# Optimization experiments

Measured on AMD Instinct MI355X. Metric: run time of the kernel, lower is better.

## Reference

```python
"""Two layers of a hybrid parallel-branch backbone for a flow-matching generator over latent tokens.

Inputs:
  x      (BATCH, SEQ, D_MODEL)    noisy latent tokens (flattened grid, row = t // GRID_W, col = t % GRID_W)
  c      (BATCH, D_MODEL)         per-sample conditioning vector (timestep + pooled condition)
  ctx    (BATCH, CTX_LEN, D_MODEL) context tokens, an un-noised prefix processed by the same layers
  c_ctx  (D_MODEL,)               learned constant conditioning vector for context tokens
  per-layer weights stacked over DEPTH.
Output:
  (BATCH, SEQ, D_MODEL) latent stream after DEPTH layers.

Each layer: sandwich RMSNorm with adaLN shift/scale/gate, one combined input projection feeding two
parallel token mixers (windowed GQA with sink logits, differential attention), each widened with a SiLU
gate path, projected to D_MODEL, merged by per-channel sigmoid gates, then one output projection.
"""
import math
import jax, jax.numpy as jnp
from jax import lax
import numpy as np

D_MODEL = 2048
BATCH = 2
SEQ = 8192
DEPTH = 2

GRID_W = 64
CTX_LEN = 256
HEAD_DIM = 128
A_Q_HEADS = D_MODEL // HEAD_DIM
A_KV_HEADS = A_Q_HEADS // 4
A_GROUP = A_Q_HEADS // A_KV_HEADS
WINDOW = 128
BLOCK = 128
B_QK_DIM = HEAD_DIM
B_V_DIM = 2 * B_QK_DIM
B_HEADS = D_MODEL // B_V_DIM
A_WIDTH = A_Q_HEADS * HEAD_DIM
A_KV_WIDTH = A_KV_HEADS * HEAD_DIM
B_QK_WIDTH = B_HEADS * 2 * B_QK_DIM
B_WIDTH = B_HEADS * B_V_DIM
KV_SPLITS = (A_KV_WIDTH, A_KV_WIDTH, B_QK_WIDTH, B_WIDTH)
Q_SPLITS = (A_WIDTH, A_WIDTH, B_QK_WIDTH, B_WIDTH, D_MODEL, D_MODEL)
KV_COLS = sum(KV_SPLITS)
Q_COLS = sum(Q_SPLITS)
IN_COLS = KV_COLS + Q_COLS
ROPE_THETA = 10000.0
EPS = 1e-6
NEG = -1e30
ADA_STD = 0.5


def rmsnorm(x, g):
    xf = x.astype(jnp.float32)
    y = xf * lax.rsqrt(jnp.mean(xf * xf, axis=-1, keepdims=True) + EPS)
    return (y * g.astype(jnp.float32)).astype(x.dtype)


def split_cols(p, sizes):
    idx = np.cumsum(sizes)[:-1].tolist()
    return jnp.split(p, idx, axis=-1)


def axial_rope_tables(n_lat):
    rows = n_lat // GRID_W
    r = jnp.repeat(jnp.arange(rows, dtype=jnp.float32), GRID_W)
    col = jnp.tile(jnp.arange(GRID_W, dtype=jnp.float32), rows)
    n_freq = HEAD_DIM // 4
    inv = ROPE_THETA ** (-jnp.arange(n_freq, dtype=jnp.float32) / n_freq)
    ang = jnp.concatenate([r[:, None] * inv, col[:, None] * inv], axis=-1)
    return jnp.cos(ang), jnp.sin(ang)


def apply_rope(x, cos, sin):
    half = x.shape[-1] // 2
    x1, x2 = x[..., :half], x[..., half:]
    c = cos[None, :, None, :].astype(x.dtype)
    s = sin[None, :, None, :].astype(x.dtype)
    return jnp.concatenate([x1 * c - x2 * s, x2 * c + x1 * s], axis=-1)


def adaln(cvec, w, b):
    m = jax.nn.silu(cvec) @ w + b
    return jnp.split(m, 3, axis=-1)


def window_gqa_latent(q, k, v, k_ctx, v_ctx, sink):
    B, S = q.shape[0], q.shape[1]
    C = k_ctx.shape[1]
    nb = S // BLOCK
    scale = HEAD_DIM ** -0.5
    qb = q.reshape(B, nb, BLOCK, A_KV_HEADS, A_GROUP, HEAD_DIM) * scale
    pad = ((0, 0), (BLOCK, BLOCK), (0, 0), (0, 0))
    kb = jnp.pad(k, pad).reshape(B, nb + 2, BLOCK, A_KV_HEADS, HEAD_DIM)
    vb = jnp.pad(v, pad).reshape(B, nb + 2, BLOCK, A_KV_HEADS, HEAD_DIM)
    kw = jnp.concatenate([kb[:, :-2], kb[:, 1:-1], kb[:, 2:]], axis=2)
    vw = jnp.concatenate([vb[:, :-2], vb[:, 1:-1], vb[:, 2:]], axis=2)
    s_loc = jnp.einsum('bnqhgd,bnkhd->bnhgqk', qb, kw).astype(jnp.float32)
    blk = jnp.arange(nb)[:, None, None]
    qpos = blk * BLOCK + jnp.arange(BLOCK)[None, :, None]
    kpos = (blk - 1) * BLOCK + jnp.arange(3 * BLOCK)[None, None, :]
    valid = (kpos >= 0) & (kpos < S) & (jnp.abs(qpos - kpos) <= WINDOW)
    s_loc = jnp.where(valid[None, :, None, None], s_loc, NEG)
    s_ctx = jnp.einsum('bnqhgd,bchd->bnhgqc', qb, k_ctx).astype(jnp.float32)
    s_sink = jnp.broadcast_to(sink.astype(jnp.float32).reshape(1, 1, A_KV_HEADS, A_GROUP, 1, 1),
                              s_ctx.shape[:-1] + (1,))
    p = jax.nn.softmax(jnp.concatenate([s_loc, s_ctx, s_sink], axis=-1), axis=-1)
    p_loc = p[..., :3 * BLOCK].astype(v.dtype)
    p_ctx = p[..., 3 * BLOCK:3 * BLOCK + C].astype(v.dtype)
    o = (jnp.einsum('bnhgqk,bnkhd->bnqhgd', p_loc, vw)
         + jnp.einsum('bnhgqc,bchd->bnqhgd', p_ctx, v_ctx))
    return o.reshape(B, S, A_WIDTH)


def window_gqa_context(q, k, v, sink):
    B, C = q.shape[0], q.shape[1]
    qg = q.reshape(B, C, A_KV_HEADS, A_GROUP, HEAD_DIM) * (HEAD_DIM ** -0.5)
    s = jnp.einsum('bqhgd,bkhd->bhgqk', qg, k).astype(jnp.float32)
    s_sink = jnp.broadcast_to(sink.astype(jnp.float32).reshape(1, A_KV_HEADS, A_GROUP, 1, 1),
                              s.shape[:-1] + (1,))
    p = jax.nn.softmax(jnp.concatenate([s, s_sink], axis=-1), axis=-1)[..., :C].astype(v.dtype)
    o = jnp.einsum('bhgqk,bkhd->bqhgd', p, v)
    return o.reshape(B, C, A_WIDTH)


def diff_attn_latent(q, k_all, v_all, lam):
    B, S = q.shape[0], q.shape[1]
    nb = S // BLOCK
    qb = jnp.moveaxis(q.reshape(B, nb, BLOCK, B_HEADS, 2, B_QK_DIM) * (B_QK_DIM ** -0.5), 1, 0)

    def one_block(qblk):
        s = jnp.einsum('bqhmd,bkhmd->bhmqk', qblk, k_all).astype(jnp.float32)
        p = jax.nn.softmax(s, axis=-1)
        pd = (p[:, :, 0] - lam * p[:, :, 1]).astype(v_all.dtype)
        return jnp.einsum('bhqk,bkhe->bqhe', pd, v_all)

    o = lax.map(one_block, qb)
    return jnp.moveaxis(o, 0, 1).reshape(B, S, B_HEADS, B_V_DIM)


def diff_attn_context(q, k, v, lam):
    s = jnp.einsum('bqhmd,bkhmd->bhmqk', q * (B_QK_DIM ** -0.5), k).astype(jnp.float32)
    p = jax.nn.softmax(s, axis=-1)
    pd = (p[:, :, 0] - lam * p[:, :, 1]).astype(v.dtype)
    return jnp.einsum('bhqk,bkhe->bqhe', pd, v)


def diff_output(o, g_sub, lam_init):
    B, L = o.shape[0], o.shape[1]
    return (rmsnorm(o, g_sub) * (1.0 - lam_init)).reshape(B, L, B_WIDTH)


def branch_merge(o_a, z_a, o_b, z_b, g_a, g_b, wpa, wpb, wo):
    y_a = (o_a * jax.nn.silu(z_a)) @ wpa
    y_b = (o_b * jax.nn.silu(z_b)) @ wpb
    return (jax.nn.sigmoid(g_a) * y_a + jax.nn.sigmoid(g_b) * y_b) @ wo


def setup_inputs(seed: int = 0) -> dict:
    key = jax.random.key(seed)
    ks = jax.random.split(key, 16)
    f32 = jnp.float32
    D = D_MODEL
    nrm = lambda k, shape, s: jax.random.normal(k, shape, f32) * s
    return {
        "x": nrm(ks[0], (BATCH, SEQ, D), 1.0),
        "c": nrm(ks[1], (BATCH, D), 1.0),
        "ctx": nrm(ks[2], (BATCH, CTX_LEN, D), 1.0),
        "c_ctx": nrm(ks[3], (D,), 1.0),
        "w_ada": nrm(ks[4], (DEPTH, D, 3 * D), ADA_STD * D ** -0.5),
        "b_ada": nrm(ks[5], (DEPTH, 3 * D), 0.01),
        "g_pre": 1.0 + nrm(ks[6], (DEPTH, D), 0.02),
        "g_post": 1.0 + nrm(ks[7], (DEPTH, D), 0.02),
        "w_in": nrm(ks[8], (DEPTH, D, IN_COLS), D ** -0.5),
        "sink": nrm(ks[9], (DEPTH, A_Q_HEADS), 1.0),
        "lam_qk": nrm(ks[10], (DEPTH, 4, B_QK_DIM), 0.1),
        "g_subln": 1.0 + nrm(ks[11], (DEPTH, B_V_DIM), 0.02),
        "w_proj_a": nrm(ks[12], (DEPTH, A_WIDTH, D), A_WIDTH ** -0.5),
        "w_proj_b": nrm(ks[13], (DEPTH, B_WIDTH, D), B_WIDTH ** -0.5),
        "w_out": nrm(ks[14], (DEPTH, D, D), D ** -0.5),
    }


def reference(x, c, ctx, c_ctx, w_ada, b_ada, g_pre, g_post, w_in, sink, lam_qk, g_subln,
              w_proj_a, w_proj_b, w_out):
    B, S = x.shape[0], x.shape[1]
    C = ctx.shape[1]
    cos, sin = axial_rope_tables(S)
    for l in range(DEPTH):
        last = l == DEPTH - 1
        lam_init = 0.8 - 0.6 * math.exp(-0.3 * l)
        lq1, lk1, lq2, lk2 = [t.astype(jnp.float32) for t in lam_qk[l]]
        lam = jnp.exp(jnp.sum(lq1 * lk1)) - jnp.exp(jnp.sum(lq2 * lk2)) + lam_init

        sh_x, sc_x, gt_x = adaln(c, w_ada[l], b_ada[l])
        sh_c, sc_c, gt_c = adaln(c_ctx, w_ada[l], b_ada[l])
        hx = rmsnorm(x, g_pre[l]) * (1.0 + sc_x[:, None]) + sh_x[:, None]
        hc = rmsnorm(ctx, g_pre[l]) * (1.0 + sc_c) + sh_c

        px = hx @ w_in[l]
        k_a, v_a, k_b, v_b = split_cols(px[..., :KV_COLS], KV_SPLITS)
        q_a, z_a, q_b, z_b, g_a, g_b = split_cols(px[..., KV_COLS:], Q_SPLITS)
        q_a = apply_rope(q_a.reshape(B, S, A_Q_HEADS, HEAD_DIM), cos, sin)
        k_a = apply_rope(k_a.reshape(B, S, A_KV_HEADS, HEAD_DIM), cos, sin)
        v_a = v_a.reshape(B, S, A_KV_HEADS, HEAD_DIM)
        q_b = apply_rope(q_b.reshape(B, S, 2 * B_HEADS, B_QK_DIM), cos, sin).reshape(B, S, B_HEADS, 2, B_QK_DIM)
        k_b = apply_rope(k_b.reshape(B, S, 2 * B_HEADS, B_QK_DIM), cos, sin).reshape(B, S, B_HEADS, 2, B_QK_DIM)
        v_b = v_b.reshape(B, S, B_HEADS, B_V_DIM)

        pc_kv = hc @ w_in[l][:, :KV_COLS]
        kc_a, vc_a, kc_b, vc_b = split_cols(pc_kv, KV_SPLITS)
        kc_a = kc_a.reshape(B, C, A_KV_HEADS, HEAD_DIM)
        vc_a = vc_a.reshape(B, C, A_KV_HEADS, HEAD_DIM)
        kc_b = kc_b.reshape(B, C, B_HEADS, 2, B_QK_DIM)
        vc_b = vc_b.reshape(B, C, B_HEADS, B_V_DIM)

        o_a = window_gqa_latent(q_a, k_a, v_a, kc_a, vc_a, sink[l])
        k_all = jnp.concatenate([kc_b, k_b], axis=1)
        v_all = jnp.concatenate([vc_b, v_b], axis=1)
        o_b = diff_output(diff_attn_latent(q_b, k_all, v_all, lam), g_subln[l], lam_init)
        out_x = branch_merge(o_a, z_a, o_b, z_b, g_a, g_b, w_proj_a[l], w_proj_b[l], w_out[l])

        if not last:
            pc_q = hc @ w_in[l][:, KV_COLS:]
            qc_a, zc_a, qc_b, zc_b, gc_a, gc_b = split_cols(pc_q, Q_SPLITS)
            oc_a = window_gqa_context(qc_a.reshape(B, C, A_Q_HEADS, HEAD_DIM), kc_a, vc_a, sink[l])
            oc_b = diff_output(diff_attn_context(qc_b.reshape(B, C, B_HEADS, 2, B_QK_DIM), kc_b, vc_b, lam),
                               g_subln[l], lam_init)
            out_c = branch_merge(oc_a, zc_a, oc_b, zc_b, gc_a, gc_b, w_proj_a[l], w_proj_b[l], w_out[l])
            ctx = ctx + gt_c * rmsnorm(out_c, g_post[l])

        x = x + gt_x[:, None] * rmsnorm(out_x, g_post[l])
    return x
```

## Files before the change

kernel.hip:

```cpp
#include <hip/hip_runtime.h>
#include <hip/hip_bf16.h>
#include <hip/hip_cooperative_groups.h>
#include <cstdio>
#include <cstdint>
#include <cmath>
namespace cg = cooperative_groups;

constexpr int DM = 2048, NB = 2, SEQ = 8192, DEPTH = 2, CTX = 256;
constexpr int RPB = CTX + SEQ;
constexpr int MROWS = NB * RPB;
constexpr int INC = 17408;
constexpr int C_KA = 0, C_VA = 512, C_KB = 1024, C_VB = 3072, C_QA = 5120, C_ZA = 7168, C_QB = 9216, C_ZB = 11264, C_GA = 13312, C_GB = 15360;
constexpr float EPS = 1e-6f;

namespace pg8 {
#define PG8_LAS __attribute__((address_space(3)))
typedef unsigned short bf16_t;
typedef short bf16x8 __attribute__((ext_vector_type(8)));
typedef float f32x4 __attribute__((ext_vector_type(4)));
typedef unsigned u32x4 __attribute__((ext_vector_type(4)));
constexpr int BM = 256, BK = 64, HALF = 128, HTB = HALF * BK * 2  , STAGE_BYTES = 8 * HTB, NXCD = 8, WGM = 8;

__host__ __device__ __forceinline__ int lds_byte(int r, int c) { const int st = (r >> 4) * 2 + (c >> 5), rr = r & 15, cc = c & 31, ob = rr * 64 + cc * 2; return st * 1024 + (ob ^ (((ob >> 9) & 1) << 5)); }
__host__ __device__ __forceinline__ void stage_rc(int b, int& R, int& C) { const int st = b / 1024, sb = b % 1024, swz = sb ^ (((sb >> 9) & 1) << 5); R = (st >> 1) * 16 + swz / 64; C = (st & 1) * 32 + (swz % 64) / 2; }
// ... 260 lines not shown
    pmax = fmaxf(__uint_as_float(rr[0]), __uint_as_float(rr[1])); }
  if (__builtin_expect(__all(pmax - m_reg <= THR / SCALE), 1)) { mn = m_reg; alpha = 1.f; }
  else { mn = fmaxf(m_reg, pmax); alpha = __builtin_amdgcn_exp2f((m_reg - mn) * C); m_reg = mn; }
  float mnC = -mn * C;
  for (int r = 0; r < 16; ++r) p0[r] = fmaf(p0[r], C, mnC); for (int r = 0; r < 16; ++r) p1[r] = fmaf(p1[r], C, mnC);
  for (int r = 0; r < 16; ++r) p0[r] = __builtin_amdgcn_exp2f(p0[r]);
}
__device__ __forceinline__ void finishSM(f32x16& p0, f32x16& p1, float alpha, float& l_reg, bf16x8& pa0, bf16x8& pa1, bf16x8& pa2, bf16x8& pa3) {
  for (int r = 0; r < 16; ++r) p1[r] = __builtin_amdgcn_exp2f(p1[r]);
  float ps = 0; for (int r = 0; r < 16; ++r) ps += p0[r]; for (int r = 0; r < 16; ++r) ps += p1[r];
  { auto rr = __builtin_amdgcn_permlane32_swap(__float_as_uint(ps), __float_as_uint(ps), false, false);
    ps = __uint_as_float(rr[0]) + __uint_as_float(rr[1]); }
  l_reg = l_reg * alpha + ps;
#define PK4(P, BASE, OUT) do { unsigned a0 = cvtpk(P[BASE + 0], P[BASE + 1]), a1 = cvtpk(P[BASE + 2], P[BASE + 3]);   \
    unsigned b0 = cvtpk(P[BASE + 4], P[BASE + 5]), b1 = cvtpk(P[BASE + 6], P[BASE + 7]);                              \
    auto r0 = __builtin_amdgcn_permlane32_swap(a0, b0, false, false); auto r1 = __builtin_amdgcn_permlane32_swap(a1, b1, false, false); \
    u32x4 w = {r0[0], r1[0], r0[1], r1[1]}; OUT = *reinterpret_cast<bf16x8*>(&w); } while (0)
  PK4(p0, 0, pa0); PK4(p0, 8, pa1); PK4(p1, 0, pa2); PK4(p1, 8, pa3);
#undef PK4
}
__device__ __forceinline__ void qkt(f32x16& p0, f32x16& p1, const bf16* Ks, const bf16x8* qr, int r32, int hi) {
  p0 = f32x16{}; p1 = f32x16{};
  for (int d0 = 0; d0 < 8; ++d0) { int cb = (d0 * 16 + hi * 8) * 2;
    bf16x8 b0 = *reinterpret_cast<const bf16x8*>((const char*)Ks + KSWZ(r32, cb));
    bf16x8 b1 = *reinterpret_cast<const bf16x8*>((const char*)Ks + KSWZ(32 + r32, cb));
    p0 = __builtin_amdgcn_mfma_f32_32x32x16_bf16(b0, qr[d0], p0, 0, 0, 0);
    p1 = __builtin_amdgcn_mfma_f32_32x32x16_bf16(b1, qr[d0], p1, 0, 0, 0); }
}
__device__ __forceinline__ int v_st(int k, int c) { const int kk = (k & ~0xC) | ((k & 4) << 1) | ((k & 8) >> 1); return ((kk >> 3) * 4 + (c >> 5)) * 512 + ((kk & 7) * 32 + (c & 31)) * 2; }
__device__ __forceinline__ int v_rd_base(int lane) { return ((lane & 3) << 3) | (((lane >> 2) & 3) << 6) | (((lane >> 4) & 1) << 5) | (((lane >> 5) & 1) << 8); }
constexpr int v_rd_off(int d0, int ks, int half) { return d0 * 512 + ks * 4096 + half * 2048; }
template <int OFF> __device__ __forceinline__ s16x4 tr_read(int vb) {
  s16x4 r; asm volatile("ds_read_b64_tr_b16 %0, %1 offset:%2" : "=&v"(r) : "v"(vb), "i"(OFF) : "memory"); return r;
}
template <int D0> __device__ __forceinline__ void pv_one(f32x16& od, int vb, bf16x8 pa0, bf16x8 pa1, bf16x8 pa2, bf16x8 pa3) {
  const s16x4 l0 = tr_read<v_rd_off(D0, 0, 0)>(vb), h0 = tr_read<v_rd_off(D0, 0, 1)>(vb), l1 = tr_read<v_rd_off(D0, 1, 0)>(vb), h1 = tr_read<v_rd_off(D0, 1, 1)>(vb);
  const s16x4 l2 = tr_read<v_rd_off(D0, 2, 0)>(vb), h2 = tr_read<v_rd_off(D0, 2, 1)>(vb), l3 = tr_read<v_rd_off(D0, 3, 0)>(vb), h3 = tr_read<v_rd_off(D0, 3, 1)>(vb);
  asm volatile("s_waitcnt lgkmcnt(0)" ::: "memory"); SBAR();
#define PK(L, H) (bf16x8){L[0], L[1], L[2], L[3], H[0], H[1], H[2], H[3]}
  od = __builtin_amdgcn_mfma_f32_32x32x16_bf16(pa0, PK(l0, h0), od, 0, 0, 0);
  od = __builtin_amdgcn_mfma_f32_32x32x16_bf16(pa1, PK(l1, h1), od, 0, 0, 0);
  od = __builtin_amdgcn_mfma_f32_32x32x16_bf16(pa2, PK(l2, h2), od, 0, 0, 0);
  od = __builtin_amdgcn_mfma_f32_32x32x16_bf16(pa3, PK(l3, h3), od, 0, 0, 0);
#undef PK
}
__device__ __forceinline__ void pv_d0(f32x16* o, int vb, bf16x8 pa0, bf16x8 pa1, bf16x8 pa2, bf16x8 pa3) {
  pv_one<0>(o[0], vb, pa0, pa1, pa2, pa3); pv_one<1>(o[1], vb, pa0, pa1, pa2, pa3); pv_one<2>(o[2], vb, pa0, pa1, pa2, pa3); pv_one<3>(o[3], vb, pa0, pa1, pa2, pa3);
}

__device__ __forceinline__ void band_mask(f32x16& p0, f32x16& p1, int dq  , int hi) {
#pragma unroll
  for (int r = 0; r < 16; ++r) { const int d = dq - crow(r, hi);
    if ((unsigned)(d + 128) > 256u) p0[r] = -1e30f;
    if ((unsigned)(d + 96) > 256u) p1[r] = -1e30f; }
}
template <bool MASK>
__device__ __forceinline__ void attn_body(const bf16* __restrict__ Qb, const bf16* __restrict__ Kh, const bf16* __restrict__ Vh,
                                          bf16* __restrict__ Ob, int NT, int NCT, int lo, int qpos0, float sinkl2, char* lds) {
  using St = Stage<bf16>;
  int tid_ = threadIdx.x; asm volatile("" : "+v"(tid_));
  const int tid = tid_, wid = tid >> 6, lane = tid & 63, r32 = lane & 31, hi = lane >> 5;
  bf16* V_lds = (bf16*)lds; bf16* K_lds = (bf16*)(lds + 2 * SHM_V);
  float* ws = (float*)(lds + 2 * SHM_V + 2 * SHM_K) + wid * 64; float* li_l = ws; float* al_l = ws + 32;
  float m_reg = -1e30f, l_reg = 0; f32x16 o[4] = {}; bf16x8 qr[8];
  const bf16* Qw = Qb + (long)(wid * QBLK + r32) * LDQ + hi * 8;
#pragma unroll
  for (int d0 = 0; d0 < 8; ++d0) qr[d0] = St::ld8(Qw + d0 * 16);
  const int sr = tid >> 4, sc = (tid & 15) * 8, vst0 = v_st(sr, sc), vst1 = v_st(32 + sr, sc);
  const int vb0 = (int)(uintptr_t)V_lds + v_rd_base(lane);
  const int qi = qpos0 + wid * QBLK + r32;
  struct { typename St::T vs0, vs1, ks0, ks1; } sr_[SDEPTH];
#define TROW(j) (64 * (j) + ((j) >= NCT ? lo : 0))
#define SLOAD(i, k0) do { const long k0_ = (k0); sr_[i].vs0 = St::ld8(&Vh[(k0_ + sr) * LDK + sc]); sr_[i].vs1 = St::ld8(&Vh[(k0_ + 32 + sr) * LDK + sc]); \
    sr_[i].ks0 = St::ld8(&Kh[(k0_ + sr) * LDK + sc]); sr_[i].ks1 = St::ld8(&Kh[(k0_ + 32 + sr) * LDK + sc]); } while (0)
#define SWRITE(b, i) do { *(bf16x8*)((char*)V_lds + (b) * SHM_V + vst0) = St::tobf(sr_[i].vs0);          \
    *(bf16x8*)((char*)V_lds + (b) * SHM_V + vst1) = St::tobf(sr_[i].vs1); int kc = sc * 2;               \
    *(bf16x8*)((char*)K_lds + (b) * SHM_K + KSWZ(sr, kc)) = St::tobf(sr_[i].ks0);                       \
    *(bf16x8*)((char*)K_lds + (b) * SHM_K + KSWZ(32 + sr, kc)) = St::tobf(sr_[i].ks1); } while (0)
#define SWAIT() do { if constexpr (SDEPTH == 2) asm volatile("s_waitcnt vmcnt(4)" ::: "memory"); else asm volatile("s_waitcnt vmcnt(0)" ::: "memory"); } while (0)
#define RESC(a) do { if (__any((a) < 1.f)) { if (hi == 0) al_l[r32] = (a); asm volatile("s_waitcnt lgkmcnt(0)" ::: "memory"); \
    for (int d = 0; d < 4; ++d) for (int r = 0; r < 16; ++r) o[d][r] *= al_l[crow(r, hi)]; } } while (0)
#define AMASK(P0, P1, j) do { if constexpr (MASK) { if ((j) >= NCT) band_mask(P0, P1, qi - (lo + 64 * ((j) - NCT)), hi); } } while (0)
  f32x16 pA0, pA1, pB0, pB1; float mnA, mnB, alA, alB; bf16x8 pa0, pa1, pa2, pa3;
  constexpr int SE = 0, SO = SDEPTH - 1;
  SLOAD(SE, TROW(0)); asm volatile("s_waitcnt vmcnt(0)" ::: "memory"); SWRITE(0, SE); __syncthreads();
  qkt(pA0, pA1, K_lds, qr, r32, hi); AMASK(pA0, pA1, 0); partialSM(pA0, pA1, m_reg, mnA, alA);
  SLOAD(SO, TROW(1)); if constexpr (SDEPTH == 2) { if (2 < NT) SLOAD(SE, TROW(2)); }
  SWAIT(); SWRITE(1, SO); __syncthreads();
  for (int j = 1; j + 1 < NT; j += 2) {
    SBAR(); qkt(pB0, pB1, (bf16*)((char*)K_lds + SHM_K), qr, r32, hi); AMASK(pB0, pB1, j);
    finishSM(pA0, pA1, alA, l_reg, pa0, pa1, pa2, pa3); SBAR();
    SLOAD(SO, TROW(j + SDEPTH)); SBAR();
    pv_d0(o, vb0, pa0, pa1, pa2, pa3); partialSM(pB0, pB1, m_reg, mnB, alB);
    __syncthreads(); SWAIT(); SWRITE(0, SE);
    RESC(alB); __syncthreads();
    SBAR(); qkt(pA0, pA1, K_lds, qr, r32, hi); AMASK(pA0, pA1, j + 1);
    finishSM(pB0, pB1, alB, l_reg, pa0, pa1, pa2, pa3); SBAR();
    if (SDEPTH == 1 || j + 3 < NT) SLOAD(SE, TROW(j + 1 + SDEPTH)); SBAR();
    pv_d0(o, vb0 + (int)SHM_V, pa0, pa1, pa2, pa3); partialSM(pA0, pA1, m_reg, mnA, alA);
    __syncthreads(); SWAIT(); SWRITE(1, SO);
    RESC(alA); __syncthreads();
  }
  SBAR(); qkt(pB0, pB1, (bf16*)((char*)K_lds + SHM_K), qr, r32, hi); AMASK(pB0, pB1, NT - 1);
  finishSM(pA0, pA1, alA, l_reg, pa0, pa1, pa2, pa3); SBAR();
  pv_d0(o, vb0, pa0, pa1, pa2, pa3); partialSM(pB0, pB1, m_reg, mnB, alB);
  __syncthreads(); RESC(alB);
  finishSM(pB0, pB1, alB, l_reg, pa0, pa1, pa2, pa3); SBAR();
  pv_d0(o, vb0 + (int)SHM_V, pa0, pa1, pa2, pa3);
  l_reg += __builtin_amdgcn_exp2f(sinkl2 - m_reg * (SCALE * 1.4426950408889634f));
  if (hi == 0) li_l[r32] = l_reg; asm volatile("s_waitcnt lgkmcnt(0)" ::: "memory");
  float rli[16];
#pragma unroll
  for (int r = 0; r < 16; ++r) rli[r] = __builtin_amdgcn_rcpf(li_l[crow(r, hi)]);
  bf16* Ow = Ob + (long)(wid * QBLK) * LDO;
#pragma unroll
  for (int r = 0; r < 16; ++r) { int orow = crow(r, hi);
    for (int d0 = 0; d0 < 4; ++d0) { const float v = o[d0][r] * rli[r]; const unsigned u = __builtin_bit_cast(unsigned, v);
      Ow[(long)orow * LDO + d0 * 32 + r32] = (bf16)((u + 0x7fffu + ((u >> 16) & 1u)) >> 16); } }
  __syncthreads();
#undef TROW
#undef SLOAD
#undef SWRITE
#undef SWAIT
#undef RESC
#undef AMASK
}

#define ATT_LAS __attribute__((address_space(3)))
__device__ __forceinline__ void attn_body_v256(const bf16* __restrict__ Qb, const bf16* __restrict__ Kh, const bf16* __restrict__ Vh,
                                               bf16* __restrict__ Ob, int NT, ATT_LAS unsigned char* ldsl) {
  using St = Stage<bf16>;
  int tid_ = threadIdx.x; asm volatile("" : "+v"(tid_));
  const int tid = tid_, wid = __builtin_amdgcn_readfirstlane(tid >> 6), lane = tid & 63, r32 = lane & 31, hi = lane >> 5;
  char* lds = (char*)ldsl;
  char* V_lds = lds; char* K_lds = lds + 65536;
  float* ws = (float*)(lds + 98304) + wid * 64; float* li_l = ws; float* al_l = ws + 32;
  float m_reg = -1e30f, l_reg = 0; f32x16 o[8] = {}; bf16x8 qr[8];
  const bf16* Qw = Qb + (long)(wid * QBLK + r32) * LDQ + hi * 8;
#pragma unroll
  for (int d0 = 0; d0 < 8; ++d0) qr[d0] = St::ld8(Qw + d0 * 16);
  unsigned offK0, offV0;
  { const int row = wid * 4 + (lane >> 4), colB = ((lane & 15) * 16) ^ ((row & 7) << 4); offK0 = (unsigned)row * (LDK * 2) + (unsigned)colB;
    const int sub = wid * 2 + (lane >> 5), kkhi = sub >> 2, cblk = sub & 3, within = (lane & 31) * 16, kk = kkhi * 8 + (within >> 6);
    const int k = (kk & ~0xC) | ((kk & 4) << 1) | ((kk & 8) >> 1), c = cblk * 32 + ((within & 63) >> 1);
    offV0 = (unsigned)k * (LDK * 2) + (unsigned)c * 2; }
  const int vb0 = (int)(uintptr_t)V_lds + v_rd_base(lane);
#define DMA_TILE(j, buf) do { const char* kb_ = (const char*)Kh + (size_t)(j) * (64 * LDK * 2) + offK0; const char* vb_ = (const char*)Vh + (size_t)(j) * (64 * LDK * 2) + offV0; \
    _Pragma("unroll") for (int i_ = 0; i_ < 2; ++i_) __builtin_amdgcn_global_load_lds((const unsigned*)(kb_ + i_ * (32 * LDK * 2)), (ATT_LAS unsigned*)(ldsl + 65536 + (buf) * 16384 + (i_ * 8 + wid) * 1024), 16, 0, 0); \
    _Pragma("unroll") for (int i_ = 0; i_ < 4; ++i_) __builtin_amdgcn_global_load_lds((const unsigned*)(vb_ + (i_ & 1) * (32 * LDK * 2) + (i_ >> 1) * 256), (ATT_LAS unsigned*)(ldsl + (buf) * 32768 + (i_ * 8 + wid) * 1024), 16, 0, 0); } while (0)
#define RESC8(a) do { if (__any((a) < 1.f)) { if (hi == 0) al_l[r32] = (a); asm volatile("s_waitcnt lgkmcnt(0)" ::: "memory"); \
    for (int d = 0; d < 8; ++d) for (int r = 0; r < 16; ++r) o[d][r] *= al_l[crow(r, hi)]; } } while (0)
#define TILE_SYNC() do { asm volatile("s_waitcnt vmcnt(0)" ::: "memory"); __builtin_amdgcn_s_barrier(); asm volatile("" ::: "memory"); } while (0)
  f32x16 p0, p1; float mn, al; bf16x8 pa0, pa1, pa2, pa3;
  DMA_TILE(0, 0);
  for (int j = 0; j < NT; j += 2) {
    TILE_SYNC(); DMA_TILE(j + 1, 1);
    qkt(p0, p1, (const bf16*)K_lds, qr, r32, hi); partialSM(p0, p1, m_reg, mn, al); RESC8(al); finishSM(p0, p1, al, l_reg, pa0, pa1, pa2, pa3); SBAR();
    pv_d0(o, vb0, pa0, pa1, pa2, pa3); pv_d0(o + 4, vb0 + 16384, pa0, pa1, pa2, pa3);
    TILE_SYNC(); if (j + 2 < NT) DMA_TILE(j + 2, 0);
    qkt(p0, p1, (const bf16*)(K_lds + 16384), qr, r32, hi); partialSM(p0, p1, m_reg, mn, al); RESC8(al); finishSM(p0, p1, al, l_reg, pa0, pa1, pa2, pa3); SBAR();
    pv_d0(o, vb0 + 32768, pa0, pa1, pa2, pa3); pv_d0(o + 4, vb0 + 32768 + 16384, pa0, pa1, pa2, pa3);
  }
  if (hi == 0) li_l[r32] = l_reg; asm volatile("s_waitcnt lgkmcnt(0)" ::: "memory");
  float rli[16];
#pragma unroll
  for (int r = 0; r < 16; ++r) rli[r] = __builtin_amdgcn_rcpf(li_l[crow(r, hi)]);
  bf16* Ow = Ob + (long)(wid * QBLK) * LDO;
#pragma unroll
  for (int r = 0; r < 16; ++r) { int orow = crow(r, hi);
#pragma unroll
    for (int d0 = 0; d0 < 8; ++d0) { const float v = o[d0][r] * rli[r]; const unsigned u = __builtin_bit_cast(unsigned, v);
      Ow[(long)orow * LDO + d0 * 32 + r32] = (bf16)((u + 0x7fffu + ((u >> 16) & 1u)) >> 16); } }
#undef DMA_TILE
#undef RESC8
#undef TILE_SYNC
}
}

constexpr size_t MiB = 1u << 20;
constexpr size_t SLOT = (size_t)MROWS * DM * 2;
constexpr size_t WS_MOD = 0;
constexpr size_t WS_COS = 2 * MiB, WS_SIN = 4 * MiB;
constexpr size_t WS_CTX1 = 6 * MiB;
constexpr size_t WS_WINT = 16 * MiB;
constexpr size_t WS_WPT = WS_WINT + 68 * MiB;
constexpr size_t WS_PX = WS_WPT + 48 * MiB;
constexpr size_t WS_S0 = WS_PX + (size_t)MROWS * INC * 2;
constexpr size_t WS_END = WS_S0 + 5 * SLOT;
static_assert(WS_END <= 4ull * DEPTH * DM * INC * 4, "workspace map exceeds the guaranteed 4x largest tensor");

constexpr int NWAVES = 8;
constexpr int LDS_BYTES = 147456;

#define GAS __attribute__((address_space(1)))
#define LAS __attribute__((address_space(3)))
typedef unsigned short bf16;
typedef unsigned v4u __attribute__((ext_vector_type(4)));
typedef unsigned v2u __attribute__((ext_vector_type(2)));
typedef float f32x4 __attribute__((ext_vector_type(4)));
#define LDS_WAIT() asm volatile("s_waitcnt lgkmcnt(0)" ::: "memory")
__device__ __forceinline__ unsigned f2bf(float f) { unsigned u = __builtin_bit_cast(unsigned, f); return (u + 0x7fffu + ((u >> 16) & 1u)) >> 16; }
__device__ __forceinline__ unsigned pk2(float lo, float hi) { return f2bf(lo) | (f2bf(hi) << 16); }
__device__ __forceinline__ float bflo(unsigned w) { return __builtin_bit_cast(float, w << 16); }
__device__ __forceinline__ float bfhi(unsigned w) { return __builtin_bit_cast(float, w & 0xffff0000u); }
__device__ __forceinline__ float siluf(float x) { return x / (1.f + __expf(-x)); }
__device__ __forceinline__ float sigmf(float x) { return 1.f / (1.f + __expf(-x)); }

struct Frame {
    LAS unsigned char* lds;
    int vcu, G;
    const float *x, *c, *ctx, *c_ctx, *w_ada, *b_ada, *g_pre, *g_post, *w_in, *sink, *lam_qk, *g_subln, *w_pa, *w_pb, *w_out;
    float* out; unsigned char* ws;
};

#define FRESH_IDS int tid_ = threadIdx.x; asm volatile("" : "+v"(tid_)); const int tid = tid_, lane = tid & 63, wave = __builtin_amdgcn_readfirstlane(tid >> 6); (void)lane; (void)wave;

__device__ __forceinline__ float wave_sum(float v) {
#pragma unroll
    for (int o = 1; o < 64; o <<= 1) v += __shfl_xor(v, o);
    return v;
}
__device__ __forceinline__ void p0_transpose_item(const float* W, int K, int N, bf16* WT, int row_off, LAS float* scr, int item, int lane) {
    const int nblk = N / 32, kb = item / nblk, nb = item % nblk, k0 = 64 * kb, n0 = 32 * nb;
#pragma unroll 8
    for (int i = 0; i < 32; ++i) { const int kk = 2 * i + (lane >> 5); scr[kk * 33 + (lane & 31)] = W[(size_t)(k0 + kk) * N + n0 + (lane & 31)]; }
    LDS_WAIT(); asm volatile("" ::: "memory");
    const int c = lane & 7;
#pragma unroll
    for (int j = 0; j < 4; ++j) { const int n = (lane >> 3) + 8 * j; const LAS float* s = scr + (8 * c) * 33 + n;
        v4u o; o.x = pk2(s[0 * 33], s[1 * 33]); o.y = pk2(s[2 * 33], s[3 * 33]); o.z = pk2(s[4 * 33], s[5 * 33]); o.w = pk2(s[6 * 33], s[7 * 33]);
        *(GAS v4u*)(WT + (size_t)(row_off + n0 + n) * K + k0 + 8 * c) = o; }
    LDS_WAIT(); asm volatile("" ::: "memory");
}

#define GW_LOOP(var, n) for (int var = F.vcu * NWAVES + wave; var < (n); var += F.G * NWAVES)

__device__ __forceinline__ int win_row_off(int n0) {
    const int tile = n0 >> 8; const bool rope = tile < 2 || (tile >= 4 && tile < 12) || (tile >= 20 && tile < 28) || (tile >= 36 && tile < 44);
    if (!rope) return 0;
    const int w = n0 & 255, hsel = w >> 7, half = (w >> 6) & 1, i = w & 63;
    return (half * 128 + hsel * 64 + i) - w;
}
__device__ __forceinline__ void ph_prologue(Frame& F) {
    FRESH_IDS
    for (int ait = F.vcu; ait < 192; ait += F.G) {
        const int l = ait / 96, n0 = (ait % 96) * 64;
        LAS float* sv = (LAS float*)F.lds;
        LAS float* red = (LAS float*)(F.lds + 32768);
        for (int k = tid; k < DM; k += NWAVES * 64) { sv[k] = siluf(F.c[k]); sv[DM + k] = siluf(F.c[DM + k]); sv[2 * DM + k] = siluf(F.c_ctx[k]); }
        __syncthreads();
        const float* W = F.w_ada + (size_t)l * DM * 6144 + n0 + lane;
        float a0 = 0.f, a1 = 0.f, a2 = 0.f;
        const int kb = wave * 256;
#pragma unroll 8
        for (int k = 0; k < 256; ++k) { const float w = W[(size_t)(kb + k) * 6144]; a0 += sv[kb + k] * w; a1 += sv[DM + kb + k] * w; a2 += sv[2 * DM + kb + k] * w; }
        red[(wave * 3 + 0) * 64 + lane] = a0; red[(wave * 3 + 1) * 64 + lane] = a1; red[(wave * 3 + 2) * 64 + lane] = a2;
        __syncthreads();
        if (wave < 3) { float s = 0.f;
#pragma unroll
            for (int w = 0; w < 8; ++w) s += red[(w * 3 + wave) * 64 + lane];
            float* mod = (float*)(F.ws + WS_MOD);
            mod[(size_t)(l * 3 + wave) * 6144 + n0 + lane] = s + F.b_ada[(size_t)l * 6144 + n0 + lane]; }
        __syncthreads();
    }
    { float* ct = (float*)(F.ws + WS_COS); float* st = (float*)(F.ws + WS_SIN);
      for (int i = (F.vcu * NWAVES * 64) + tid; i < SEQ * 64; i += F.G * NWAVES * 64) {
          const int t = i >> 6, j = i & 63, f = j & 31; const float pos = (float)((j < 32) ? (t >> 6) : (t & 63));
          const float inv = expf(-(float)f * (9.210340371976184f / 32.f)); const float ang = pos * inv;
          ct[i] = cosf(ang); st[i] = sinf(ang); } }
    LAS float* scr = (LAS float*)(F.lds + wave * 16384);
    constexpr int I_IN = (DM / 64) * (INC / 32), I_P = (DM / 64) * (DM / 32);
    bf16* WinT = (bf16*)(F.ws + WS_WINT); bf16* WpT = (bf16*)(F.ws + WS_WPT);
    GW_LOOP(it, I_IN + 6 * I_P) {
        if (it < I_IN) { p0_transpose_item(F.w_in, DM, INC, WinT, win_row_off(32 * (it % (INC / 32))), scr, it, lane); continue; }
        const int r = it - I_IN, mi = r / I_P, ii = r % I_P, l = mi / 3, w = mi % 3;
        const float* W = (w == 0 ? F.w_pa : (w == 1 ? F.w_pb : F.w_out)) + (size_t)l * DM * DM;
        p0_transpose_item(W, DM, DM, WpT + (size_t)mi * DM * DM, 0, scr, ii, lane);
    }
}

__device__ __forceinline__ void ph_hnorm(Frame& F, int l, const float* xcur, const float* ctxcur) {
    FRESH_IDS
    bf16* H = (bf16*)(F.ws + WS_S0);
    const float* gp = F.g_pre + (size_t)l * DM;
    GW_LOOP(row, MROWS) {
        const int b = row / RPB, rr = row % RPB; const float* src; int v;
        if (rr < CTX) { src = ctxcur + (size_t)(b * CTX + rr) * DM; v = 2; } else { src = xcur + (size_t)(b * SEQ + rr - CTX) * DM; v = b; }
        const float* md = (const float*)(F.ws + WS_MOD) + (size_t)(l * 3 + v) * 6144;
        f32x4 xv[8]; float s = 0.f;
#pragma unroll
        for (int j = 0; j < 8; ++j) { xv[j] = ((const f32x4*)src)[lane + 64 * j]; s += (xv[j].x * xv[j].x + xv[j].y * xv[j].y) + (xv[j].z * xv[j].z + xv[j].w * xv[j].w); }
        const float rs = rsqrtf(wave_sum(s) * (1.f / DM) + EPS);
#pragma unroll
        for (int j = 0; j < 8; ++j) { const int q = lane + 64 * j;
            const f32x4 g = ((const f32x4*)gp)[q], sh = ((const f32x4*)md)[q], sc = ((const f32x4*)(md + DM))[q];
            const f32x4 y = (xv[j] * rs) * g * (sc + 1.f) + sh;
            v2u o; o.x = pk2(y.x, y.y); o.y = pk2(y.z, y.w);
            *(v2u*)(H + (size_t)row * DM + 4 * q) = o; }
    }
}

__device__ __forceinline__ void ph_rope(Frame& F) {
    FRESH_IDS
    bf16* PX = (bf16*)(F.ws + WS_PX);
    const float* ct = (const float*)(F.ws + WS_COS); const float* st = (const float*)(F.ws + WS_SIN);
    const unsigned total = (unsigned)NB * SEQ * 52 * 8;
    for (unsigned idx = (unsigned)(F.vcu * NWAVES * 64 + tid); idx < total; idx += (unsigned)(F.G * NWAVES * 64)) {
        const unsigned ch = idx & 7, hr = idx >> 3, hh = hr % 52, rowL = hr / 52, b = rowL / SEQ, t = rowL % SEQ;
        const int col = (hh < 4) ? (C_KA + hh * 128) : (hh < 20) ? (C_KB + (hh - 4) * 128) : (hh < 36) ? (C_QA + (hh - 20) * 128) : (C_QB + (hh - 36) * 128);
        bf16* p = PX + (size_t)(b * RPB + CTX + t) * INC + col + ch * 8;
        const v4u x1 = *(const v4u*)p, x2 = *(const v4u*)(p + 64);
        const f32x4 c0 = *(const f32x4*)(ct + t * 64 + ch * 8), c1 = *(const f32x4*)(ct + t * 64 + ch * 8 + 4);
        const f32x4 s0 = *(const f32x4*)(st + t * 64 + ch * 8), s1 = *(const f32x4*)(st + t * 64 + ch * 8 + 4);
        v4u y1, y2;
#define ROPE2(W, CA, SA, CB, SB) { const float a0 = bflo(x1.W), a1 = bfhi(x1.W), b0 = bflo(x2.W), b1 = bfhi(x2.W); \
            y1.W = pk2(a0 * CA - b0 * SA, a1 * CB - b1 * SB); y2.W = pk2(b0 * CA + a0 * SA, b1 * CB + a1 * SB); }
        ROPE2(x, c0.x, s0.x, c0.y, s0.y) ROPE2(y, c0.z, s0.z, c0.w, s0.w) ROPE2(z, c1.x, s1.x, c1.y, s1.y) ROPE2(w, c1.z, s1.z, c1.w, s1.w)
#undef ROPE2
        *(v4u*)p = y1; *(v4u*)(p + 64) = y2;
    }
}

__device__ __forceinline__ void ph_convert_win(Frame& F, int l) {
    FRESH_IDS
    LAS float* scr = (LAS float*)(F.lds + wave * 16384);
    constexpr int I_IN = (DM / 64) * (INC / 32);
    bf16* WinT = (bf16*)(F.ws + WS_WINT);
    GW_LOOP(it, I_IN) p0_transpose_item(F.w_in + (size_t)l * DM * INC, DM, INC, WinT, win_row_off(32 * (it % (INC / 32))), scr, it, lane);
}

__device__ __forceinline__ void ph_attn(Frame& F, int l, char* lds) {
    const att::bf16* PX = (const att::bf16*)(F.ws + WS_PX);
    att::bf16* OA = (att::bf16*)(F.ws + WS_S0);
    att::bf16* OB0 = (att::bf16*)(F.ws + WS_S0 + SLOT);
    const float NINF = -INFINITY;
    const int nB = 1024, nA = 1024, nC = (l == 0) ? 64 : 0;
    for (int u = F.vcu; u < nB + nA + nC; u += F.G) {
        if (u < nB) {
            const int hd = u >> 5, qb = u & 31, b = hd >> 4, h8 = (hd >> 1) & 7, m = hd & 1;
            const size_t qrow = (size_t)b * RPB + CTX + qb * 256, krow = (size_t)b * RPB;
            att::attn_body_v256(PX + qrow * INC + C_QB + (h8 * 2 + m) * 128, PX + krow * INC + C_KB + (h8 * 2 + m) * 128, PX + krow * INC + C_VB + h8 * 256,
                                OB0 + (size_t)m * (SLOT / 2) + qrow * DM + h8 * 256, RPB / 64, F.lds);
            __syncthreads();
        } else if (u < nB + nA) {
            const int v = u - nB, b = v >> 9, hq = (v >> 5) & 15, qb = v & 31, kvh = hq >> 2, q0 = qb * 256;
            const int lo = (q0 - 128 > 0) ? q0 - 128 : 0, he = (q0 + 384 < SEQ) ? q0 + 384 : SEQ, nloc = (he - lo) >> 6;
            const size_t qrow = (size_t)b * RPB + CTX + q0, krow = (size_t)b * RPB;
            const float sk = F.sink[l * 16 + hq] * 1.4426950408889634f;
            att::attn_body<true>(PX + qrow * INC + C_QA + hq * 128, PX + krow * INC + C_KA + kvh * 128, PX + krow * INC + C_VA + kvh * 128,
                                 OA + qrow * DM + hq * 128, 4 + nloc, 4, lo, q0, sk, lds);
        } else {
            const int v = u - nB - nA;
            if (v < 32) {
                const int hd = v, b = hd >> 4, h8 = (hd >> 1) & 7, m = hd & 1; const size_t krow = (size_t)b * RPB;
                att::attn_body_v256(PX + krow * INC + C_QB + (h8 * 2 + m) * 128, PX + krow * INC + C_KB + (h8 * 2 + m) * 128, PX + krow * INC + C_VB + h8 * 256,
                                    OB0 + (size_t)m * (SLOT / 2) + krow * DM + h8 * 256, 4, F.lds);
                __syncthreads();
            } else {
                const int w = v - 32, b = w >> 4, hq = w & 15, kvh = hq >> 2; const size_t krow = (size_t)b * RPB;
                const float sk = F.sink[l * 16 + hq] * 1.4426950408889634f;
                att::attn_body<false>(PX + krow * INC + C_QA + hq * 128, PX + krow * INC + C_KA + kvh * 128, PX + krow * INC + C_VA + kvh * 128,
                                      OA + krow * DM + hq * 128, 4, 4, 0, 0, sk, lds);
            }
        }
    }
}

__device__ __forceinline__ void ph_post(Frame& F, int l) {
    FRESH_IDS
    const bf16* PX = (const bf16*)(F.ws + WS_PX);
    const bf16* OA = (const bf16*)(F.ws + WS_S0); const bf16* OB0 = (const bf16*)(F.ws + WS_S0 + SLOT); const bf16* OB1 = (const bf16*)(F.ws + WS_S0 + 2 * SLOT);
    bf16* GA = (bf16*)(F.ws + WS_S0 + 3 * SLOT); bf16* GB = (bf16*)(F.ws + WS_S0 + 4 * SLOT);
    const float lam_init = 0.8f - 0.6f * expf(-0.3f * (float)l);
    const float* lq = F.lam_qk + (size_t)l * 512;
    const float d1 = wave_sum(lq[lane] * lq[128 + lane] + lq[64 + lane] * lq[192 + lane]);
    const float d2 = wave_sum(lq[256 + lane] * lq[384 + lane] + lq[320 + lane] * lq[448 + lane]);
    const float lam = expf(d1) - expf(d2) + lam_init;
    const f32x4 gs = ((const f32x4*)(F.g_subln + (size_t)l * 256))[lane] * (1.f - lam_init);
    GW_LOOP(row, MROWS) {
        if (l != 0 && (row % RPB) < CTX) continue;
        const size_t ro = (size_t)row * DM, rp = (size_t)row * INC;
#pragma unroll
        for (int j = 0; j < 8; ++j) { const int c = 4 * (lane + 64 * j);
            const v2u oa = *(const v2u*)(OA + ro + c), za = *(const v2u*)(PX + rp + C_ZA + c);
            v2u o; o.x = pk2(bflo(oa.x) * siluf(bflo(za.x)), bfhi(oa.x) * siluf(bfhi(za.x))); o.y = pk2(bflo(oa.y) * siluf(bflo(za.y)), bfhi(oa.y) * siluf(bfhi(za.y)));
            *(v2u*)(GA + ro + c) = o; }
#pragma unroll
        for (int j = 0; j < 8; ++j) { const int c = 256 * j + 4 * lane;
            const v2u o0 = *(const v2u*)(OB0 + ro + c), o1 = *(const v2u*)(OB1 + ro + c), zb = *(const v2u*)(PX + rp + C_ZB + c);
            f32x4 d; d.x = bflo(o0.x) - lam * bflo(o1.x); d.y = bfhi(o0.x) - lam * bfhi(o1.x); d.z = bflo(o0.y) - lam * bflo(o1.y); d.w = bfhi(o0.y) - lam * bfhi(o1.y);
            const float ss = wave_sum((d.x * d.x + d.y * d.y) + (d.z * d.z + d.w * d.w));
            const float rs = rsqrtf(ss * (1.f / 256.f) + EPS);
            const f32x4 y = d * rs * gs;
            v2u o; o.x = pk2(y.x * siluf(bflo(zb.x)), y.y * siluf(bfhi(zb.x))); o.y = pk2(y.z * siluf(bflo(zb.y)), y.w * siluf(bfhi(zb.y)));
            *(v2u*)(GB + ro + c) = o; }
    }
}

__device__ __forceinline__ void ph_merge(Frame& F, int l) {
    FRESH_IDS
    const bf16* PX = (const bf16*)(F.ws + WS_PX);
    const bf16* YA = (const bf16*)(F.ws + WS_S0); const bf16* YB = (const bf16*)(F.ws + WS_S0 + SLOT); bf16* MG = (bf16*)(F.ws + WS_S0 + 2 * SLOT);
    const unsigned total = (unsigned)MROWS * (DM / 8);
    for (unsigned i = (unsigned)(F.vcu * NWAVES * 64 + tid); i < total; i += (unsigned)(F.G * NWAVES * 64)) {
        const unsigned row = i >> 8, c = (i & 255) * 8;
        if (l != 0 && (row % RPB) < CTX) continue;
        const v4u ya = *(const v4u*)(YA + (size_t)row * DM + c), yb = *(const v4u*)(YB + (size_t)row * DM + c);
        const v4u ga = *(const v4u*)(PX + (size_t)row * INC + C_GA + c), gb = *(const v4u*)(PX + (size_t)row * INC + C_GB + c);
        v4u o;
#define MRG(W) o.W = pk2(sigmf(bflo(ga.W)) * bflo(ya.W) + sigmf(bflo(gb.W)) * bflo(yb.W), sigmf(bfhi(ga.W)) * bfhi(ya.W) + sigmf(bfhi(gb.W)) * bfhi(yb.W));
        MRG(x) MRG(y) MRG(z) MRG(w)
#undef MRG
        *(v4u*)(MG + (size_t)row * DM + c) = o;
    }
}

__device__ __forceinline__ void ph_res(Frame& F, int l, const float* xcur, const float* ctxcur) {
    FRESH_IDS
    const bf16* OX = (const bf16*)(F.ws + WS_S0 + 3 * SLOT);
    bf16* H = (bf16*)(F.ws + WS_S0);
    const float* gp = F.g_post + (size_t)l * DM;
    const bool nxt = (l + 1 < DEPTH);
    const float* gpn = F.g_pre + (size_t)(l + 1) * DM;
    GW_LOOP(row, MROWS) {
        const int b = row / RPB, rr = row % RPB; const float* src; float* dst; int v;
        if (rr < CTX) { if (!nxt) continue; src = ctxcur + (size_t)(b * CTX + rr) * DM; dst = nullptr; v = 2; }
        else { src = xcur + (size_t)(b * SEQ + rr - CTX) * DM; dst = F.out + (size_t)(b * SEQ + rr - CTX) * DM; v = b; }
        const float* gt = (const float*)(F.ws + WS_MOD) + (size_t)(l * 3 + v) * 6144 + 2 * DM;
        f32x4 ov[8]; float s = 0.f;
#pragma unroll
        for (int j = 0; j < 8; ++j) { const v2u w = *(const v2u*)(OX + (size_t)row * DM + 4 * (lane + 64 * j));
            ov[j] = (f32x4){bflo(w.x), bfhi(w.x), bflo(w.y), bfhi(w.y)}; s += (ov[j].x * ov[j].x + ov[j].y * ov[j].y) + (ov[j].z * ov[j].z + ov[j].w * ov[j].w); }
        const float rs = rsqrtf(wave_sum(s) * (1.f / DM) + EPS);
        float s2 = 0.f;
#pragma unroll
        for (int j = 0; j < 8; ++j) { const int q = lane + 64 * j;
            const f32x4 g = ((const f32x4*)gp)[q], gate = ((const f32x4*)gt)[q], xr = ((const f32x4*)src)[q];
            ov[j] = xr + gate * ((ov[j] * rs) * g);
            if (dst) ((f32x4*)dst)[q] = ov[j];
            s2 += (ov[j].x * ov[j].x + ov[j].y * ov[j].y) + (ov[j].z * ov[j].z + ov[j].w * ov[j].w); }
        if (nxt) {
            const float* md = (const float*)(F.ws + WS_MOD) + (size_t)((l + 1) * 3 + v) * 6144;
            const float rs2 = rsqrtf(wave_sum(s2) * (1.f / DM) + EPS);
#pragma unroll
            for (int j = 0; j < 8; ++j) { const int q = lane + 64 * j;
                const f32x4 g = ((const f32x4*)gpn)[q], sh = ((const f32x4*)md)[q], sc = ((const f32x4*)(md + DM))[q];
                const f32x4 y = (ov[j] * rs2) * g * (sc + 1.f) + sh;
                v2u o; o.x = pk2(y.x, y.y); o.y = pk2(y.z, y.w);
                *(v2u*)(H + (size_t)row * DM + 4 * q) = o; }
        }
    }
}

__device__ __forceinline__ void run_gemm_in(Frame& F, const bf16* A, const bf16* Bt, bf16* O) {
    pg8::Gemm g{A, Bt, MROWS, INC, DM}; pg8::RowSkipOrder S; S.init(INC, F.G, (int)blockIdx.x, false);
    pg8::EpiRope E{O, INC, (const float*)(F.ws + WS_COS), (const float*)(F.ws + WS_SIN)};
    pg8::gemm_phase<pg8::EpiRope, pg8::RowSkipOrder, true, true>(F.lds, g, S, E);
}
__device__ __forceinline__ void run_gemm_skip(Frame& F, const bf16* A, const bf16* Bt, bf16* O, bool skip) {
    pg8::Gemm g{A, Bt, MROWS, DM, DM}; pg8::RowSkipOrder S; S.init(DM, F.G, (int)blockIdx.x, skip);
    pg8::EpiBf16 E{O, DM};
    pg8::gemm_phase<pg8::EpiBf16, pg8::RowSkipOrder, true, true>(F.lds, g, S, E);
}
template <bool ADD>
__device__ __forceinline__ void run_gemm_gate(Frame& F, const bf16* A, const bf16* Bt, bf16* O, const bf16* T, const bf16* G, bool skip) {
    pg8::Gemm g{A, Bt, MROWS, DM, DM}; pg8::RowSkipOrder S; S.init(DM, F.G, (int)blockIdx.x, skip);
    pg8::EpiGate<ADD> E{O, T, G, DM, INC};
    pg8::gemm_phase<pg8::EpiGate<ADD>, pg8::RowSkipOrder, true, true>(F.lds, g, S, E);
}

struct Args { const float* in[15]; float* out; unsigned char* ws; };
__global__ void __launch_bounds__(NWAVES * 64, 2) fwd_mega(Args args) {
    extern __shared__ __attribute__((aligned(16))) unsigned char lds[];
    cg::grid_group grid = cg::this_grid();
    Frame F;
    F.lds = (LAS unsigned char*)lds;
    F.G = gridDim.x; { const int bx = blockIdx.x; F.vcu = (F.G % 8 == 0) ? (bx % 8) * (F.G / 8) + bx / 8 : bx; }
    F.x = args.in[0]; F.c = args.in[1]; F.ctx = args.in[2]; F.c_ctx = args.in[3]; F.w_ada = args.in[4]; F.b_ada = args.in[5]; F.g_pre = args.in[6]; F.g_post = args.in[7];
    F.w_in = args.in[8]; F.sink = args.in[9]; F.lam_qk = args.in[10]; F.g_subln = args.in[11]; F.w_pa = args.in[12]; F.w_pb = args.in[13]; F.w_out = args.in[14];
    F.out = args.out; F.ws = args.ws;
    bf16* WinT = (bf16*)(F.ws + WS_WINT); bf16* WpT = (bf16*)(F.ws + WS_WPT); bf16* PX = (bf16*)(F.ws + WS_PX);
    bf16* S0 = (bf16*)(F.ws + WS_S0); bf16* S1 = (bf16*)(F.ws + WS_S0 + SLOT); bf16* S2 = (bf16*)(F.ws + WS_S0 + 2 * SLOT); bf16* S3 = (bf16*)(F.ws + WS_S0 + 3 * SLOT); bf16* S4 = (bf16*)(F.ws + WS_S0 + 4 * SLOT);

    ph_prologue(F);
    grid.sync();
#pragma unroll 1
    for (int l = 0; l < DEPTH; ++l) {
        const float* xcur = (l == 0) ? F.x : F.out;
        const float* ctxcur = (l == 0) ? F.ctx : (const float*)(F.ws + WS_CTX1);
        if (l == 0) { ph_hnorm(F, l, xcur, ctxcur); grid.sync(); }
        run_gemm_in(F, S0, WinT, PX);
        grid.sync();
        ph_attn(F, l, (char*)lds);
        grid.sync();
        ph_post(F, l);
        if (l + 1 < DEPTH) ph_convert_win(F, l + 1);
        grid.sync();
        run_gemm_gate<false>(F, S3, WpT + (size_t)(l * 3 + 0) * DM * DM, S0, S0, PX + C_GA, l != 0);
        run_gemm_gate<true>(F, S4, WpT + (size_t)(l * 3 + 1) * DM * DM, S2, S0, PX + C_GB, l != 0);
        grid.sync();
        run_gemm_skip(F, S2, WpT + (size_t)(l * 3 + 2) * DM * DM, S3, l != 0);
        grid.sync();
        ph_res(F, l, xcur, ctxcur);
        grid.sync();
    }
}

extern "C" void kernel_launch(void* const* d_in, const int* in_sizes, int n_in, void* d_out, int out_size, void* d_ws, size_t ws_size, hipStream_t stream) {
    static int grid = 0;
    if (grid == 0) {
        if (n_in != 15 || out_size != NB * SEQ * DM || ws_size < WS_END) { fprintf(stderr, "kernel_launch: unexpected shapes: n_in %d out %d ws %zu (need %zu)\n", n_in, out_size, ws_size, (size_t)WS_END); grid = -1; return; }
        int dev = 0, cus = 0, per_cu = 0;
        if (hipGetDevice(&dev) != hipSuccess || hipDeviceGetAttribute(&cus, hipDeviceAttributeMultiprocessorCount, dev) != hipSuccess) { grid = -1; return; }
        if (hipFuncSetAttribute((const void*)fwd_mega, hipFuncAttributeMaxDynamicSharedMemorySize, LDS_BYTES) != hipSuccess) { fprintf(stderr, "kernel_launch: hipFuncSetAttribute failed\n"); grid = -1; return; }
        if (hipOccupancyMaxActiveBlocksPerMultiprocessor(&per_cu, (const void*)fwd_mega, NWAVES * 64, LDS_BYTES) != hipSuccess || per_cu < 1) { fprintf(stderr, "kernel_launch: occupancy query says %d\n", per_cu); per_cu = 1; }
        (void)hipGetLastError();
        grid = cus * per_cu;
    }
    if (grid < 0) return;
    Args a{};
    for (int i = 0; i < 15; ++i) a.in[i] = (const float*)d_in[i];
    a.out = (float*)d_out; a.ws = (unsigned char*)d_ws;
    void* kargs[] = {&a};
    hipError_t e = hipLaunchCooperativeKernel((const void*)fwd_mega, dim3(grid), dim3(NWAVES * 64), kargs, LDS_BYTES, stream);
    if (e != hipSuccess) fprintf(stderr, "kernel_launch: cooperative launch failed: %s (grid %d)\n", hipGetErrorString(e), grid);
}
```

Measured before the change: 7.716 ms.

## Replace cooperative grid.sync with hierarchical per-XCD atomic barrier

Swaps every grid-wide cooperative sync inside the layer loop for a custom two-level barrier. Blocks first arrive on a per-XCD counter, then one leader per XCD arrives on a top-level counter, and the XCD generation word releases the local waiters. This is meant to cut the cost of global barriers that every block would otherwise contend on. It also drops the final barrier after the last layer's residual phase and pins the Q fragments in registers ahead of the attention loop. In exchange it adds a memset of the barrier words before each launch and relies on a spin-with-timeout protocol, which risks subtle ordering or deadlock bugs.

```diff
diff --git a/kernel.hip b/kernel.hip
--- a/kernel.hip
+++ b/kernel.hip
@@ -436,6 +436,8 @@
     for (int d = 0; d < 8; ++d) for (int r = 0; r < 16; ++r) o[d][r] *= al_l[crow(r, hi)]; } } while (0)
 #define TILE_SYNC() do { asm volatile("s_waitcnt vmcnt(0)" ::: "memory"); __builtin_amdgcn_s_barrier(); asm volatile("" ::: "memory"); } while (0)
   f32x16 p0, p1; float mn, al; bf16x8 pa0, pa1, pa2, pa3;
+#pragma unroll
+  for (int d0 = 0; d0 < 8; ++d0) asm volatile("" : "+v"(qr[d0]));
   DMA_TILE(0, 0);
   for (int j = 0; j < NT; j += 2) {
     TILE_SYNC(); DMA_TILE(j + 1, 1);
@@ -464,6 +466,7 @@
 constexpr size_t MiB = 1u << 20;
 constexpr size_t SLOT = (size_t)MROWS * DM * 2;
 constexpr size_t WS_MOD = 0;
+constexpr size_t WS_BAR = 1 * MiB, WS_BAR_BYTES = 16384;
 constexpr size_t WS_COS = 2 * MiB, WS_SIN = 4 * MiB;
 constexpr size_t WS_CTX1 = 6 * MiB;
 constexpr size_t WS_WINT = 16 * MiB;
@@ -496,6 +499,74 @@
     const float *x, *c, *ctx, *c_ctx, *w_ada, *b_ada, *g_pre, *g_post, *w_in, *sink, *lam_qk, *g_subln, *w_pa, *w_pb, *w_out;
     float* out; unsigned char* ws;
 };
+
+#define XB_TMO      128
+#define XB_XCNT(j)  (256  + 64 * (j))
+#define XB_XSUB(j)  (1280 + 64 * (j))
+#define XB_XGEN(j)  (2304 + 64 * (j))
+#define XB_TOP      3328
+#define XB_TOPGEN   3392
+#define XCD_BAR_WORDS 3456
+#define XB_SPIN_CAP (1u << 18)
+
+__device__ __forceinline__ unsigned xb_ld(unsigned* p)              { return __hip_atomic_load(p, __ATOMIC_RELAXED, __HIP_MEMORY_SCOPE_AGENT); }
+__device__ __forceinline__ unsigned xb_add(unsigned* p, unsigned v) { return __hip_atomic_fetch_add(p, v, __ATOMIC_RELAXED, __HIP_MEMORY_SCOPE_AGENT); }
+__device__ __forceinline__ unsigned xb_xcc_id() { return (unsigned)__builtin_amdgcn_s_getreg((3 << 11) | 20) & 0xFu; }
+#define XB_SPIN(cond, bar) do { unsigned _sp = 0; while (cond) { __builtin_amdgcn_s_sleep(1); \
+    if ((++_sp & 255u) == 0u) { if (xb_ld(&(bar)[XB_TMO])) break; if (_sp > XB_SPIN_CAP) { atomicAdd(&(bar)[XB_TMO], 1u); break; } } } } while (0)
+
+struct XcdBarrier {
+    unsigned* bar; unsigned x;
+    volatile LAS unsigned* st;
+};
+
+__device__ __forceinline__ XcdBarrier xcd_barrier_post(unsigned* bar, volatile LAS unsigned* st) {
+    XcdBarrier b; b.bar = bar; b.x = xb_xcc_id(); b.st = st;
+    if (threadIdx.x == 0) (void)xb_add(&bar[XB_XCNT(b.x)], 1u);
+    return b;
+}
+__device__ __forceinline__ void xcd_barrier_complete(unsigned* bar, unsigned x, unsigned& nloc, unsigned& nx) {
+    const unsigned G = gridDim.x * gridDim.y * gridDim.z;
+    unsigned sum, cnt, mine, sp = 0u;
+    for (;;) {
+        sum = 0u; cnt = 0u; mine = 0u;
+#pragma unroll
+        for (unsigned j = 0; j < 16; ++j) { const unsigned c = xb_ld(&bar[XB_XCNT(j)]); sum += c; cnt += (c > 0u) ? 1u : 0u; mine = (j == x) ? c : mine; }
+        if (sum == G) break;
+        __builtin_amdgcn_s_sleep(1);
+        if ((++sp & 255u) == 0u) { if (xb_ld(&bar[XB_TMO])) break; if (sp > XB_SPIN_CAP) { atomicAdd(&bar[XB_TMO], 1u); break; } }
+    }
+    nloc = mine > 0u ? mine : 1u; nx = cnt > 0u ? cnt : 1u;
+}
+
+__device__ __forceinline__ void xcd_barrier(const XcdBarrier& b) {
+    asm volatile("s_waitcnt vmcnt(0)" ::: "memory");
+    __syncthreads();
+    if (threadIdx.x == 0) {
+        unsigned* bar = b.bar;
+        __builtin_amdgcn_s_waitcnt(0);
+        unsigned nloc = b.st[0], nx = b.st[1];
+        if (nloc == 0u) { xcd_barrier_complete(bar, b.x, nloc, nx); b.st[0] = nloc; b.st[1] = nx; }
+        const unsigned old = xb_add(&bar[XB_XSUB(b.x)], 1u);
+        const unsigned gen = old / nloc;
+        if (old + 1u == (gen + 1u) * nloc) {
+            __builtin_amdgcn_fence(__ATOMIC_RELEASE, "agent");
+            asm volatile("s_waitcnt vmcnt(0)" ::: "memory");
+            const unsigned og = xb_add(&bar[XB_TOP], 1u);
+            const unsigned tg = og / nx;
+            if (og + 1u == (tg + 1u) * nx) xb_add(&bar[XB_TOPGEN], 1u);
+            else XB_SPIN(xb_ld(&bar[XB_TOPGEN]) == tg, bar);
+            __builtin_amdgcn_fence(__ATOMIC_ACQUIRE, "agent");
+            xb_add(&bar[XB_XGEN(b.x)], 1u);
+            asm volatile("s_waitcnt vmcnt(0)" ::: "memory");
+        } else {
+            XB_SPIN(xb_ld(&bar[XB_XGEN(b.x)]) == gen, bar);
+            __builtin_amdgcn_fence(__ATOMIC_ACQUIRE, "agent");
+            asm volatile("s_waitcnt vmcnt(0)" ::: "memory");
+        }
+    }
+    __syncthreads();
+}
 
 #define FRESH_IDS int tid_ = threadIdx.x; asm volatile("" : "+v"(tid_)); const int tid = tid_, lane = tid & 63, wave = __builtin_amdgcn_readfirstlane(tid >> 6); (void)lane; (void)wave;
 
@@ -763,6 +834,10 @@
     F.x = args.in[0]; F.c = args.in[1]; F.ctx = args.in[2]; F.c_ctx = args.in[3]; F.w_ada = args.in[4]; F.b_ada = args.in[5]; F.g_pre = args.in[6]; F.g_post = args.in[7];
     F.w_in = args.in[8]; F.sink = args.in[9]; F.lam_qk = args.in[10]; F.g_subln = args.in[11]; F.w_pa = args.in[12]; F.w_pb = args.in[13]; F.w_out = args.in[14];
     F.out = args.out; F.ws = args.ws;
+    volatile LAS unsigned* MISC = (volatile LAS unsigned*)(F.lds + 131072 + 320);
+    if (threadIdx.x < 32) MISC[threadIdx.x] = 0u;
+    __syncthreads();
+    const XcdBarrier bar = xcd_barrier_post((unsigned*)(F.ws + WS_BAR), MISC + 8);
     bf16* WinT = (bf16*)(F.ws + WS_WINT); bf16* WpT = (bf16*)(F.ws + WS_WPT); bf16* PX = (bf16*)(F.ws + WS_PX);
     bf16* S0 = (bf16*)(F.ws + WS_S0); bf16* S1 = (bf16*)(F.ws + WS_S0 + SLOT); bf16* S2 = (bf16*)(F.ws + WS_S0 + 2 * SLOT); bf16* S3 = (bf16*)(F.ws + WS_S0 + 3 * SLOT); bf16* S4 = (bf16*)(F.ws + WS_S0 + 4 * SLOT);
 
@@ -772,21 +847,21 @@
     for (int l = 0; l < DEPTH; ++l) {
         const float* xcur = (l == 0) ? F.x : F.out;
         const float* ctxcur = (l == 0) ? F.ctx : (const float*)(F.ws + WS_CTX1);
-        if (l == 0) { ph_hnorm(F, l, xcur, ctxcur); grid.sync(); }
+        if (l == 0) { ph_hnorm(F, l, xcur, ctxcur); xcd_barrier(bar); }
         run_gemm_in(F, S0, WinT, PX);
-        grid.sync();
+        xcd_barrier(bar);
         ph_attn(F, l, (char*)lds);
-        grid.sync();
+        xcd_barrier(bar);
         ph_post(F, l);
         if (l + 1 < DEPTH) ph_convert_win(F, l + 1);
-        grid.sync();
+        xcd_barrier(bar);
         run_gemm_gate<false>(F, S3, WpT + (size_t)(l * 3 + 0) * DM * DM, S0, S0, PX + C_GA, l != 0);
         run_gemm_gate<true>(F, S4, WpT + (size_t)(l * 3 + 1) * DM * DM, S2, S0, PX + C_GB, l != 0);
-        grid.sync();
+        xcd_barrier(bar);
         run_gemm_skip(F, S2, WpT + (size_t)(l * 3 + 2) * DM * DM, S3, l != 0);
-        grid.sync();
+        xcd_barrier(bar);
         ph_res(F, l, xcur, ctxcur);
-        grid.sync();
+        if (l + 1 < DEPTH) xcd_barrier(bar);
     }
 }
 
@@ -802,6 +877,7 @@
         grid = cus * per_cu;
     }
     if (grid < 0) return;
+    if (hipMemsetAsync((char*)d_ws + WS_BAR, 0, WS_BAR_BYTES, stream) != hipSuccess) { fprintf(stderr, "kernel_launch: memset of the barrier words failed\n"); return; }
     Args a{};
     for (int i = 0; i < 15; ++i) a.in[i] = (const float*)d_in[i];
     a.out = (float*)d_out; a.ws = (unsigned char*)d_ws;
```

New measurement: 7.542 ms. 2.3% less time.
